# Performance work log

Hardware: AMD Instinct MI355X
Metric: run time of the kernel (lower is better)

Reference implementation:

```python
"""Hybrid diffusion / flow-matching backbone layer over latent tokens with a context prefix.

Each layer runs two token mixers as parallel head groups (Hymba-style) on the same
adaLN-modulated RMSNorm input:
  * differential attention (Diff-Transformer): 8 heads, two softmax maps per head,
    weights = softmax(q1 k1^T) - lambda * softmax(q2 k2^T), per-head RMSNorm, * (1 - lambda_init)
  * multi-head latent attention (DeepSeek-V3): 8 heads, low-rank q and kv compression,
    decoupled rotary key shared across heads
Both are fed by ONE combined input projection and merged by concatenation into ONE output
projection. The channel mixer is a gated MLP whose gate branch passes a centred depthwise
convolution (width 3) before SiLU. Latent positions use 2-D axial rotary embeddings
(row = t // GRID_W, col = t % GRID_W); context tokens carry no position. Context tokens
share all layer weights, are modulated by c_ctx, and read only context tokens; latent
queries attend in one softmax to all context keys plus all latent keys (bidirectional).

Inputs:  x (BATCH, SEQ, D_MODEL), c (BATCH, D_MODEL), ctx (BATCH, CTX_LEN, D_MODEL), c_ctx (D_MODEL,),
         per-layer parameters stacked on a leading DEPTH axis.
Output:  latent stream (BATCH, SEQ, D_MODEL) after the final RMSNorm.
"""
import math
import jax, jax.numpy as jnp
from jax import lax

D_MODEL = 2048
BATCH = 4
SEQ = 2048
DEPTH = 1

CTX_LEN = 256
GRID_W = 64

HEAD_DIM = 128
DA_HEADS = 8
DA_HALF = HEAD_DIM // 2
MLA_HEADS = 8
MLA_NOPE = 128
MLA_ROPE = 64
MLA_V = 128
Q_RANK = 384
KV_RANK = 256
ROPE_DIM = 64
ROPE_BASE = 10000.0
D_FF = 5632
CONV_W = 3
N_MOD = 6
EPS = 1e-6
Q_BLOCK = 128

DA_WIDTH = DA_HEADS * HEAD_DIM
MLA_WIDTH = MLA_HEADS * MLA_V
MIX_WIDTH = DA_WIDTH + MLA_WIDTH
MLA_QK = MLA_NOPE + MLA_ROPE
IN_WIDTH = 3 * DA_WIDTH + Q_RANK + KV_RANK + MLA_ROPE
DA_SCALE = 1.0 / math.sqrt(DA_HALF)
MLA_SCALE = 1.0 / math.sqrt(MLA_QK)


def _rmsnorm(x, w):
    xf = x.astype(jnp.float32)
    y = xf * lax.rsqrt(jnp.mean(xf * xf, axis=-1, keepdims=True) + EPS)
    return y.astype(x.dtype) * w


def _modulate(h, shift, scale):
    return h * (1.0 + scale) + shift


def _axial_rope_tables(n_tokens):
    rows = n_tokens // GRID_W
    row = jnp.broadcast_to(jnp.arange(rows)[:, None], (rows, GRID_W)).reshape(-1).astype(jnp.float32)
    col = jnp.broadcast_to(jnp.arange(GRID_W)[None, :], (rows, GRID_W)).reshape(-1).astype(jnp.float32)
    nf = ROPE_DIM // 4
    inv = ROPE_BASE ** (-jnp.arange(nf, dtype=jnp.float32) / nf)
    ang_r = row[:, None] * inv
    ang_c = col[:, None] * inv
    return (jnp.cos(ang_r), jnp.sin(ang_r), jnp.cos(ang_c), jnp.sin(ang_c))


def _rot(x, cos, sin):
    cos = cos.astype(x.dtype)
    sin = sin.astype(x.dtype)
    x1, x2 = jnp.split(x, 2, axis=-1)
    return jnp.concatenate([x1 * cos - x2 * sin, x2 * cos + x1 * sin], axis=-1)


def _axial_rope(x, tabs):
    cos_r, sin_r, cos_c, sin_c = tabs
    xr, xc = jnp.split(x, 2, axis=-1)
    return jnp.concatenate([_rot(xr, cos_r, sin_r), _rot(xc, cos_c, sin_c)], axis=-1)


def _mixer_inputs(h, tabs, w_in, q_norm_w, kv_norm_w, w_uq, w_ukv):
    """Combined input projection partitioned among the head groups; tabs=None for context."""
    B, T, _ = h.shape
    p = h @ w_in
    o1, o2, o3 = DA_WIDTH, 2 * DA_WIDTH, 3 * DA_WIDTH
    o4 = o3 + Q_RANK
    o5 = o4 + KV_RANK

    def heads(a, n):
        return a.reshape(B, T, n, -1).transpose(0, 2, 1, 3)

    q_da = heads(p[..., :o1], DA_HEADS)
    k_da = heads(p[..., o1:o2], DA_HEADS)
    v_da = heads(p[..., o2:o3], DA_HEADS)
    c_q = _rmsnorm(p[..., o3:o4], q_norm_w)
    c_kv = _rmsnorm(p[..., o4:o5], kv_norm_w)
    k_rope = p[..., o5:][:, None]
    q_mla = heads(c_q @ w_uq, MLA_HEADS)
    kv = heads(c_kv @ w_ukv, MLA_HEADS)
    q_nope, q_rope = q_mla[..., :MLA_NOPE], q_mla[..., MLA_NOPE:]
    k_nope, v_mla = kv[..., :MLA_NOPE], kv[..., MLA_NOPE:]
    if tabs is not None:
        q_da = jnp.concatenate([_axial_rope(q_da[..., :DA_HALF], tabs), _axial_rope(q_da[..., DA_HALF:], tabs)], -1)
        k_da = jnp.concatenate([_axial_rope(k_da[..., :DA_HALF], tabs), _axial_rope(k_da[..., DA_HALF:], tabs)], -1)
        q_rope = _axial_rope(q_rope, tabs)
        k_rope = _axial_rope(k_rope, tabs)
    q_mla = jnp.concatenate([q_nope, q_rope], axis=-1)
    k_mla = jnp.concatenate([k_nope, jnp.broadcast_to(k_rope, (B, MLA_HEADS, T, MLA_ROPE))], axis=-1)
    return q_da, k_da, v_da, q_mla, k_mla, v_mla


def _diff_attend(q, k, v, lam):
    q1, q2 = jnp.split(q, 2, axis=-1)
    k1, k2 = jnp.split(k, 2, axis=-1)
    s1 = jnp.einsum('bhqd,bhkd->bhqk', q1, k1).astype(jnp.float32) * DA_SCALE
    s2 = jnp.einsum('bhqd,bhkd->bhqk', q2, k2).astype(jnp.float32) * DA_SCALE
    w = jax.nn.softmax(s1, axis=-1) - lam * jax.nn.softmax(s2, axis=-1)
    return jnp.einsum('bhqk,bhkd->bhqd', w.astype(v.dtype), v)


def _softmax_attend(q, k, v, scale):
    s = jnp.einsum('bhqd,bhkd->bhqk', q, k).astype(jnp.float32) * scale
    p = jax.nn.softmax(s, axis=-1)
    return jnp.einsum('bhqk,bhkd->bhqd', p.astype(v.dtype), v)


def _sweep(block_fn, q):
    """Apply block_fn to consecutive 128-query blocks of q (B, H, S, d)."""
    B, H, S, d = q.shape
    nb = S // Q_BLOCK
    qb = q.reshape(B, H, nb, Q_BLOCK, d).transpose(2, 0, 1, 3, 4)
    out = lax.map(block_fn, qb)
    return out.transpose(1, 2, 0, 3, 4).reshape(B, H, S, out.shape[-1])


def _merge_heads(o_da, o_mla, subln_w, lambda_init):
    o_da = _rmsnorm(o_da, subln_w) * (1.0 - lambda_init)
    B, _, T, _ = o_da.shape
    o_da = o_da.transpose(0, 2, 1, 3).reshape(B, T, DA_WIDTH)
    o_mla = o_mla.transpose(0, 2, 1, 3).reshape(B, T, MLA_WIDTH)
    return jnp.concatenate([o_da, o_mla], axis=-1)


def _conv_ffn(h, w_up, conv_w, conv_b, w_down):
    g, u = jnp.split(h @ w_up, 2, axis=-1)
    T = g.shape[1]
    pad = CONV_W // 2
    gp = jnp.pad(g, ((0, 0), (pad, pad), (0, 0)))
    g = sum(gp[:, j:j + T] * conv_w[j] for j in range(CONV_W)) + conv_b
    return (jax.nn.silu(g) * u) @ w_down


def setup_inputs(seed: int = 0) -> dict:
    key = jax.random.key(seed)
    ks = jax.random.split(key, 24)
    f32 = jnp.float32

    def nrm(k, shape, fan_in, gain=1.0):
        return (gain * fan_in ** -0.5) * jax.random.normal(k, shape, f32)

    def gain(k, shape):
        return 1.0 + 0.05 * jax.random.normal(k, shape, f32)

    L = DEPTH
    return {
        "x": jax.random.normal(ks[0], (BATCH, SEQ, D_MODEL), f32),
        "c": jax.random.normal(ks[1], (BATCH, D_MODEL), f32),
        "ctx": jax.random.normal(ks[2], (BATCH, CTX_LEN, D_MODEL), f32),
        "c_ctx": jax.random.normal(ks[3], (D_MODEL,), f32),
        "w_ada": nrm(ks[4], (L, D_MODEL, N_MOD * D_MODEL), D_MODEL, 0.5),
        "b_ada": 0.02 * jax.random.normal(ks[5], (L, N_MOD * D_MODEL), f32),
        "norm1_w": gain(ks[6], (L, D_MODEL)),
        "w_in": nrm(ks[7], (L, D_MODEL, IN_WIDTH), D_MODEL),
        "q_norm_w": gain(ks[8], (L, Q_RANK)),
        "kv_norm_w": gain(ks[9], (L, KV_RANK)),
        "w_uq": nrm(ks[10], (L, Q_RANK, MLA_HEADS * MLA_QK), Q_RANK),
        "w_ukv": nrm(ks[11], (L, KV_RANK, MLA_HEADS * (MLA_NOPE + MLA_V)), KV_RANK),
        "lambda_q1": 0.1 * jax.random.normal(ks[12], (L, DA_HALF), f32),
        "lambda_k1": 0.1 * jax.random.normal(ks[13], (L, DA_HALF), f32),
        "lambda_q2": 0.1 * jax.random.normal(ks[14], (L, DA_HALF), f32),
        "lambda_k2": 0.1 * jax.random.normal(ks[15], (L, DA_HALF), f32),
        "subln_w": gain(ks[16], (L, HEAD_DIM)),
        "w_o": nrm(ks[17], (L, MIX_WIDTH, D_MODEL), MIX_WIDTH),
        "norm2_w": gain(ks[18], (L, D_MODEL)),
        "w_up": nrm(ks[19], (L, D_MODEL, 2 * D_FF), D_MODEL),
        "conv_w": nrm(ks[20], (L, CONV_W, D_FF), CONV_W),
        "conv_b": 0.02 * jax.random.normal(ks[21], (L, D_FF), f32),
        "w_down": nrm(ks[22], (L, D_FF, D_MODEL), D_FF),
        "final_w": gain(ks[23], (D_MODEL,)),
    }


def reference(x, c, ctx, c_ctx, w_ada, b_ada, norm1_w, w_in, q_norm_w, kv_norm_w, w_uq, w_ukv,
              lambda_q1, lambda_k1, lambda_q2, lambda_k2, subln_w, w_o, norm2_w, w_up,
              conv_w, conv_b, w_down, final_w):
    B, S, D = x.shape
    tabs = _axial_rope_tables(S)
    xc = jnp.broadcast_to(ctx, ctx.shape)
    sc_ = jax.nn.silu(c)
    scc = jax.nn.silu(c_ctx)
    for l in range(DEPTH):
        mod_x = (sc_ @ w_ada[l] + b_ada[l])[:, None, :]
        mod_c = (scc @ w_ada[l] + b_ada[l])[None, None, :]
        sh1, s1, g1, sh2, s2, g2 = jnp.split(mod_x, N_MOD, axis=-1)
        sh1c, s1c, g1c, sh2c, s2c, g2c = jnp.split(mod_c, N_MOD, axis=-1)
        lambda_init = 0.8 - 0.6 * math.exp(-0.3 * l)
        lam = (jnp.exp(jnp.sum(lambda_q1[l].astype(jnp.float32) * lambda_k1[l].astype(jnp.float32)))
               - jnp.exp(jnp.sum(lambda_q2[l].astype(jnp.float32) * lambda_k2[l].astype(jnp.float32)))
               + lambda_init)
        proj = (w_in[l], q_norm_w[l], kv_norm_w[l], w_uq[l], w_ukv[l])

        h = _modulate(_rmsnorm(x, norm1_w[l]), sh1, s1)
        hc = _modulate(_rmsnorm(xc, norm1_w[l]), sh1c, s1c)
        q_da, k_da, v_da, q_mla, k_mla, v_mla = _mixer_inputs(h, tabs, *proj)
        qc_da, kc_da, vc_da, qc_mla, kc_mla, vc_mla = _mixer_inputs(hc, None, *proj)
        k_da_all = jnp.concatenate([kc_da, k_da], axis=2)
        v_da_all = jnp.concatenate([vc_da, v_da], axis=2)
        k_mla_all = jnp.concatenate([kc_mla, k_mla], axis=2)
        v_mla_all = jnp.concatenate([vc_mla, v_mla], axis=2)
        o_da = _sweep(lambda qb: _diff_attend(qb, k_da_all, v_da_all, lam), q_da)
        o_mla = _sweep(lambda qb: _softmax_attend(qb, k_mla_all, v_mla_all, MLA_SCALE), q_mla)
        x = x + g1 * (_merge_heads(o_da, o_mla, subln_w[l], lambda_init) @ w_o[l])

        h2 = _modulate(_rmsnorm(x, norm2_w[l]), sh2, s2)
        x = x + g2 * _conv_ffn(h2, w_up[l], conv_w[l], conv_b[l], w_down[l])

        if l < DEPTH - 1:
            oc_da = _diff_attend(qc_da, kc_da, vc_da, lam)
            oc_mla = _softmax_attend(qc_mla, kc_mla, vc_mla, MLA_SCALE)
            xc = xc + g1c * (_merge_heads(oc_da, oc_mla, subln_w[l], lambda_init) @ w_o[l])
            hc2 = _modulate(_rmsnorm(xc, norm2_w[l]), sh2c, s2c)
            xc = xc + g2c * _conv_ffn(hc2, w_up[l], conv_w[l], conv_b[l], w_down[l])
    return _rmsnorm(x, final_w)
```

## Files before the change

### kernel.hip

```cpp
#include <hip/hip_runtime.h>
#include <hip/hip_cooperative_groups.h>
#include <cstdio>
#include <cstdint>
namespace cg = cooperative_groups;

#define LAS __attribute__((address_space(3)))
#define DI __device__ __forceinline__
typedef unsigned short bf16_t;
typedef short bf16x8 __attribute__((ext_vector_type(8)));
typedef short s16x4 __attribute__((ext_vector_type(4)));
typedef float f32x2 __attribute__((ext_vector_type(2)));
typedef float f32x4 __attribute__((ext_vector_type(4)));
typedef float f32x16 __attribute__((ext_vector_type(16)));
typedef unsigned u32x4 __attribute__((ext_vector_type(4)));
typedef unsigned u32x2 __attribute__((ext_vector_type(2)));
typedef __bf16 bf2_t __attribute__((ext_vector_type(2)));

constexpr int DM = 2048, NBATCH = 4, SEQ = 2048, CTXL = 256, NKEY = SEQ + CTXL;
constexpr int ML = NBATCH * SEQ, MC = NBATCH * CTXL, MT = ML + MC;
constexpr int INW = 3776, INWP = 3840, QRANK = 384, KVRANK = 256, DFF = 5632, NMODC = 6 * DM;
constexpr float EPS = 1e-6f;
constexpr size_t MiB = 1024 * 1024;
constexpr size_t WS_WIN = 0, WS_WUQ = 15 * MiB, WS_WUKV = 17 * MiB, WS_WO = 18 * MiB, WS_WUP = 26 * MiB, WS_WDN = 70 * MiB;
constexpr size_t WS_SMALL = 92 * MiB, WS_MOD = WS_SMALL, WS_ROPE = WS_SMALL + 256 * 1024, WS_SSQ = WS_SMALL + 512 * 1024;
constexpr size_t SSQ_BYTES = (size_t)(ML + MT) * 4;
constexpr size_t WS_BAR = WS_SSQ + 72 * 1024;
constexpr size_t WS_X1 = 93 * MiB, WS_H = 157 * MiB, WS_O1 = WS_H, WS_T = 193 * MiB;
constexpr size_t WS_QDA = WS_T, WS_KDA = WS_T + 16 * MiB, WS_VDA = WS_T + 34 * MiB, WS_CQ = WS_T + 52 * MiB, WS_CKV = WS_T + 58 * MiB,
                 WS_KR = WS_T + 63 * MiB, WS_QMLA = WS_T + 65 * MiB, WS_KVM = WS_T + 89 * MiB, WS_MRG = WS_T + 125 * MiB;
constexpr size_t WS_G = WS_T, WS_U = WS_T + 88 * MiB, WS_END = WS_T + 176 * MiB;
constexpr int LDS_MAIN = 131072, LDS_BYTES = LDS_MAIN + 64;
#ifndef PROBE_DUP
#define PROBE_DUP -1
#endif

DI unsigned pk2(float lo, float hi) { f32x2 v = {lo, hi}; bf2_t b = __builtin_convertvector(v, bf2_t); return __builtin_bit_cast(unsigned, b); }
DI float bflo(unsigned u) { return __builtin_bit_cast(float, u << 16); }
DI float bfhi(unsigned u) { return __builtin_bit_cast(float, u & 0xffff0000u); }
DI int tid_fresh() { int t = threadIdx.x; asm volatile("" : "+v"(t)); return t; }
DI float wave_sum(float v) {
#pragma unroll
    for (int o = 1; o < 64; o <<= 1) v += __shfl_xor(v, o);
    return v;
}

namespace pg8 {
constexpr int BM = 256, BK = 64, HALF = 128, HTB = HALF * BK * 2, STAGE_BYTES = 8 * HTB, NXCD = 8, WGM = 8;
DI int lds_byte(int r, int c) { const int st = (r >> 4) * 2 + (c >> 5), rr = r & 15, cc = c & 31, ob = rr * 64 + cc * 2; return st * 1024 + (ob ^ (((ob >> 9) & 1) << 5)); }
DI void stage_rc(int b, int& R, int& C) { const int st = b / 1024, sb = b % 1024, swz = sb ^ (((sb >> 9) & 1) << 5); R = (st >> 1) * 16 + swz / 64; C = (st & 1) * 32 + (swz % 64) / 2; }
DI int perm32(int rho) { const int n = rho >> 4, i = rho & 15; return 8 * (i >> 2) + 4 * n + (i & 3); }
struct Unit { int pm, pn; };
struct Gemm { const bf16_t* A; const bf16_t* Bt; int M, N, K; };
struct StaticOrder {
    int nM, nN, nwg, G, c;
    DI void init(int M, int N, int G_, int c_) { nM = M / BM; nN = N / BM; nwg = nM * nN; G = G_; c = c_; }
    DI bool next(int i, Unit& u) const {
        const long L = (long)i * G + c; if (L >= nwg) return false;
        int wgid = (int)L; { const int q = nwg / NXCD, r = nwg % NXCD, xcd = wgid % NXCD, off = wgid / NXCD; wgid = (xcd < r ? xcd * (q + 1) : r * (q + 1) + (xcd - r) * q) + off; }
        const int nig = WGM * nN, gid = wgid / nig, fm = gid * WGM, gsz = (nM - fm) < WGM ? (nM - fm) : WGM;
        u.pm = fm + ((wgid % nig) % gsz); u.pn = (wgid % nig) / gsz; return true;
    }
};

template <class Epi, class Sched, bool ALIGN_EPI>
DI void gemm_phase(LAS unsigned char* lds, const Gemm g, const Sched& S, const Epi& E) {
    const int tid = tid_fresh(), wid = __builtin_amdgcn_readfirstlane(tid >> 6), lane = tid & 63, wr = wid >> 2, wc = wid & 3, fr = lane & 15, fq = lane >> 4;
    const int K = g.K, nt = K / BK;
    unsigned voffA[2], voffB[2];
#pragma unroll
    for (int i = 0; i < 2; ++i) { int R, C; stage_rc(tid * 16 + i * 8192, R, C); const int Rb = Epi::PERM ? ((R & ~31) + perm32(R & 31)) : R;
        voffA[i] = (unsigned)(R * K + C) * 2u; voffB[i] = (unsigned)(Rb * K + C) * 2u; }
    const size_t kstep = (size_t)(BK * 2);
    const size_t hstep = (size_t)HALF * K * 2;
    const size_t tstep = 2 * hstep;
    const unsigned ldsw = (unsigned)wid * 1024u;
    const int aoff = lds_byte(wr * 64 + fr, fq * 8), boff = lds_byte(wc * 32 + fr, fq * 8);
#define PG8_SA(b, h) (((b) * 2 + (h)) * HTB)
#define PG8_SB(b, h) ((4 + (b) * 2 + (h)) * HTB)
#define PG8_STAGE(bufoff, gbase, voff) do { _Pragma("unroll") for (int _i = 0; _i < 2; ++_i) \
        __builtin_amdgcn_global_load_lds((const unsigned*)((const char*)(gbase) + (voff)[_i]), (LAS unsigned*)(lds + (bufoff) + ldsw + _i * 8192), 16, 0, 0); } while (0)
#define PG8_LDA(dst, b, h) do { _Pragma("unroll") for (int m = 0; m < 4; ++m) _Pragma("unroll") for (int k = 0; k < 2; ++k) dst[m][k] = *(const LAS bf16x8*)(lds + PG8_SA(b, h) + aoff + m * 2048 + k * 1024); } while (0)
#define PG8_LDB(dst, b, h) do { _Pragma("unroll") for (int n = 0; n < 2; ++n) _Pragma("unroll") for (int k = 0; k < 2; ++k) dst[n][k] = *(const LAS bf16x8*)(lds + PG8_SB(b, h) + boff + n * 2048 + k * 1024); } while (0)
#define PG8_MMA(ai, bj, At, Bt) do { __builtin_amdgcn_s_setprio(1); _Pragma("unroll") for (int m = 0; m < 4; ++m) _Pragma("unroll") for (int n = 0; n < 2; ++n) _Pragma("unroll") for (int k = 0; k < 2; ++k) \
// ... 137 lines not shown
                    if (gi >= 4) { const int t = row & 2047; const int pos = (gi == 5) ? (t & 63) : (t >> 6); rope4(v0, v1, rope + pos * 16 + 4 * fq); }
                    store_bf16_pair(qmla + (size_t)row * 1536 + cb, fq, v0, v1);
                    asm volatile("" ::: "memory");
                }
        }
    }
};
struct EpiKv {
    static constexpr bool PERM = false;
    bf16_t* kvm; const float* ssq_kv;
    DI void operator()(const f32x4 (&acc)[2][2][4][2], const Unit& u, int wr, int wc, int fr, int fq) const {
        const bool latent = u.pm < 32;
#pragma unroll
        for (int bj = 0; bj < 2; ++bj) {
            const int cb = u.pn * 256 + bj * 128 + wc * 32;
#pragma unroll
            for (int ai = 0; ai < 2; ++ai)
#pragma unroll
                for (int m = 0; m < 4; ++m) {
                    const int row = u.pm * 256 + ai * 128 + wr * 64 + m * 16 + fr;
                    const float rstd = rsqrtf(ssq_kv[row] * (1.0f / KVRANK) + EPS);
                    int b, t; if (latent) { b = row >> 11; t = row & 2047; } else { b = (row - ML) >> 8; t = (row - ML) & 255; }
                    const int keyrow = b * NKEY + (latent ? CTXL + t : t);
                    const f32x4 v0 = acc[ai][bj][m][0] * rstd, v1 = acc[ai][bj][m][1] * rstd;
                    store_bf16_pair(kvm + (size_t)keyrow * 2048 + cb, fq, v0, v1);
                    asm volatile("" ::: "memory");
                }
        }
    }
};
struct EpiRes {
    static constexpr bool PERM = false;
    const float* base; const float* gate; float* out;
    DI void operator()(const f32x4 (&acc)[2][2][4][2], const Unit& u, int wr, int wc, int fr, int fq) const {
        const int b = u.pm >> 3;
#pragma unroll
        for (int bj = 0; bj < 2; ++bj)
#pragma unroll
            for (int n = 0; n < 2; ++n) {
                const int col = u.pn * 256 + bj * 128 + wc * 32 + n * 16 + 4 * fq;
                const f32x4 gv = *(const f32x4*)(gate + (size_t)b * NMODC + col);
#pragma unroll
                for (int ai = 0; ai < 2; ++ai)
#pragma unroll
                    for (int m = 0; m < 4; ++m) {
                        const int row = u.pm * 256 + ai * 128 + wr * 64 + m * 16 + fr;
                        const size_t off = (size_t)row * DM + col;
                        const f32x4 bs = *(const f32x4*)(base + off);
                        *(f32x4*)(out + off) = bs + gv * acc[ai][bj][m][n];
                    }
            }
    }
};
struct EpiUp {
    static constexpr bool PERM = false;
    bf16_t *gbuf, *ubuf;
    DI void operator()(const f32x4 (&acc)[2][2][4][2], const Unit& u, int wr, int wc, int fr, int fq) const {
        const bool isg = u.pn < 22;
        bf16_t* basep = isg ? gbuf : ubuf;
        const int ct = (isg ? u.pn : u.pn - 22) * 256;
#pragma unroll
        for (int bj = 0; bj < 2; ++bj) {
            const int cb = ct + bj * 128 + wc * 32;
#pragma unroll
            for (int ai = 0; ai < 2; ++ai)
#pragma unroll
                for (int m = 0; m < 4; ++m) {
                    const int row = u.pm * 256 + ai * 128 + wr * 64 + m * 16 + fr;
                    store_bf16_pair(basep + (size_t)row * DFF + cb, fq, acc[ai][bj][m][0], acc[ai][bj][m][1]);
                }
        }
    }
};

DI s16x4 tr_read(LAS const unsigned char* p) { return __builtin_bit_cast(s16x4, __builtin_amdgcn_ds_read_tr16_b64_v4i16((LAS s16x4*)p)); }

template <int DQK>
DI void attn_pass(LAS unsigned char* lds, const bf16_t* qrow, const bf16_t* K0, int ldk0, const bf16_t* K1, int ldk1, const bf16_t* V, int ldv,
                  float cexp, f32x16 (&o)[4], float& lsum_out) {
    constexpr int KST = (DQK + 8) * 2, VST = 320, KBUF = 64 * KST, VBUF = 64 * VST, NKC = DQK / 8, KCH = (64 * NKC) / 512, NKK = DQK / 16, NT = NKEY / 64;
    const int tid = tid_fresh(), lane = tid & 63, r = lane & 31, h = lane >> 5;
    bf16x8 qf[NKK];
#pragma unroll
    for (int kk = 0; kk < NKK; ++kk) qf[kk] = *(const bf16x8*)(qrow + 16 * kk + 8 * h);
#pragma unroll
    for (int d = 0; d < 4; ++d)
#pragma unroll
        for (int i = 0; i < 16; ++i) o[d][i] = 0.f;
    float mrun = -INFINITY, lsum = 0.f;
    u32x4 kreg[KCH], vreg[2];
    constexpr int NC0 = (DQK == 64) ? 8 : 16, KCH0 = (64 * NC0) / 512;
    unsigned ksrc[KCH]; int kdst[KCH];
#pragma unroll
    for (int i = 0; i < KCH; ++i) {
        if (i < KCH0) { const int ci = tid + 512 * i, key = ci / NC0, c8 = ci % NC0; ksrc[i] = (unsigned)(key * ldk0 + 8 * c8); kdst[i] = key * KST + c8 * 16; }
        else { const int key = tid >> 3, c8 = tid & 7; ksrc[i] = (unsigned)(key * ldk1 + 8 * c8); kdst[i] = key * KST + (16 + c8) * 16; }
    }
    unsigned vsrc[2]; int vdst[2];
#pragma unroll
    for (int i = 0; i < 2; ++i) { const int ci = tid + 512 * i, key = ci >> 4, c8 = ci & 15; vsrc[i] = (unsigned)(key * ldv + 8 * c8); vdst[i] = 2 * KBUF + key * VST + c8 * 16; }
#define AT_GLOAD(t) do { const bf16_t* k0t = K0 + (size_t)(t) * 64 * ldk0; const bf16_t* k1t = K1 + (size_t)(t) * 64 * ldk1; const bf16_t* vt = V + (size_t)(t) * 64 * ldv; \
                         _Pragma("unroll") for (int i = 0; i < KCH; ++i) kreg[i] = *(const u32x4*)((i < KCH0 ? k0t : k1t) + ksrc[i]); \
                         _Pragma("unroll") for (int i = 0; i < 2; ++i) vreg[i] = *(const u32x4*)(vt + vsrc[i]); } while (0)
#define AT_LSTORE(kb_, vb_) do { _Pragma("unroll") for (int i = 0; i < KCH; ++i) *(LAS u32x4*)(lds + (kb_) * KBUF + kdst[i]) = kreg[i]; \
                          _Pragma("unroll") for (int i = 0; i < 2; ++i) *(LAS u32x4*)(lds + (vb_) * VBUF + vdst[i]) = vreg[i]; } while (0)
#define AT_PV(vb_) do { _Pragma("unroll") for (int ks = 0; ks < 4; ++ks) { const bf16x8 pf = __builtin_bit_cast(bf16x8, pprev[ks]); \
            _Pragma("unroll") for (int d = 0; d < 4; ++d) { LAS const unsigned char* ap = lds + (vb_) * VBUF + voff + (16 * ks) * VST + d * 64; \
                const s16x4 lo = tr_read(ap), hi = tr_read(ap + 8 * VST); const bf16x8 vf = __builtin_shufflevector(lo, hi, 0, 1, 2, 3, 4, 5, 6, 7); \
                o[d] = __builtin_amdgcn_mfma_f32_32x32x16_bf16(vf, pf, o[d], 0, 0, 0); } } } while (0)
    const int koff = r * KST + 16 * h;
    const int i16 = lane & 15, q4 = i16 >> 2, p4 = i16 & 3, blk = (lane >> 4) & 1;
    const int voff = 2 * KBUF + (4 * h + q4) * VST + 32 * blk + 8 * p4;
    u32x4 pprev[4];
#pragma unroll
    for (int ks = 0; ks < 4; ++ks) pprev[ks] = (u32x4){0u, 0u, 0u, 0u};
    AT_GLOAD(0); AT_LSTORE(0, 0); __syncthreads();
    int vb_prev = 2, vb_cur = 0, vb_next = 1;
#pragma unroll 1
    for (int t = 0; t < NT; ++t) {
        const int b = t & 1;
        f32x16 st[2];
#pragma unroll
        for (int kb = 0; kb < 2; ++kb) {
// ... 113 lines not shown
        const int qr = b * SEQ + qb * 256 + wave * 32 + r;
        f32x16 o[4]; float l;
        const bf16_t* qrow = QMLA + (size_t)qr * 1536 + hd * 192;
        const bf16_t* Kb = KVM + (size_t)b * NKEY * 2048 + hd * 256;
        const bf16_t* Krp = KR + (size_t)b * NKEY * 64;
        const float c = 0.07216878364870323f * LOG2E;
        attn_pass<192>(lds, qrow, Kb, 2048, Krp, 64, Kb + 128, 2048, c, o, l);
        const float inv = 1.0f / l;
        bf16_t* orow = MRG + (size_t)qr * 2048 + 1024 + hd * 128;
#pragma unroll
        for (int d = 0; d < 4; ++d)
#pragma unroll
            for (int g = 0; g < 4; ++g) { const int dv = 32 * d + 8 * g + 4 * h;
                u32x2 pw; pw.x = pk2(o[d][4 * g] * inv, o[d][4 * g + 1] * inv); pw.y = pk2(o[d][4 * g + 2] * inv, o[d][4 * g + 3] * inv);
                *(u32x2*)(orow + dv) = pw; }
    }
}

DI void ada_unit(LAS unsigned char* lds, const Ptrs& P, int u) {
    const int tid = threadIdx.x, lane = tid & 63, wave = tid >> 6;
    LAS float* sc = (LAS float*)lds; LAS float* red = (LAS float*)(lds + 40960);
    const float* c = P.in[1]; const float* cc = P.in[3]; const float* w_ada = P.in[4]; const float* b_ada = P.in[5];
    float* MOD = (float*)(P.ws + WS_MOD);
    for (int idx = tid; idx < 5 * DM; idx += 512) { const float v = idx < 4 * DM ? c[idx] : cc[idx - 4 * DM]; sc[idx] = v / (1.0f + __expf(-v)); }
    __syncthreads();
    const int cgp = tid & 15, rg = tid >> 4;
    float acc[5][4];
#pragma unroll
    for (int rr = 0; rr < 5; ++rr)
#pragma unroll
        for (int j = 0; j < 4; ++j) acc[rr][j] = 0.f;
    const float* wp = w_ada + (size_t)rg * NMODC + 64 * u + 4 * cgp;
#pragma unroll 8
    for (int i = 0; i < 64; ++i) {
        const f32x4 w = *(const f32x4*)(wp + (size_t)i * 32 * NMODC);
        const int k = rg + 32 * i;
#pragma unroll
        for (int rr = 0; rr < 5; ++rr) { const float s = sc[rr * DM + k];
#pragma unroll
            for (int j = 0; j < 4; ++j) acc[rr][j] += s * w[j]; }
    }
#pragma unroll
    for (int rr = 0; rr < 5; ++rr)
#pragma unroll
        for (int j = 0; j < 4; ++j) { float a = acc[rr][j]; a += __shfl_xor(a, 16); a += __shfl_xor(a, 32); if (lane < 16) red[(wave * 16 + lane) * 20 + rr * 4 + j] = a; }
    __syncthreads();
    if (tid < 320) { const int cg2 = tid / 20, rj = tid % 20, rr = rj >> 2, j = rj & 3; float s = 0.f;
#pragma unroll
        for (int w = 0; w < 8; ++w) s += red[(w * 16 + cg2) * 20 + rj];
        const int col = 64 * u + 4 * cg2 + j; MOD[(size_t)rr * NMODC + col] = s + b_ada[col]; }
    __syncthreads();
}

DI void transpose_unit(LAS unsigned char* lds, const float* W, int K, int N, bf16_t* Wt, int n0, int k0, const float* kscale) {
    const int tid = tid_fresh();
    LAS float* sf = (LAS float*)lds;
    if (n0 >= N) {
#pragma unroll
        for (int i = 0; i < 2; ++i) { const int idx = tid + 512 * i, kc = idx & 15, n = idx >> 4; *(u32x4*)(Wt + (size_t)(n0 + n) * K + k0 + 8 * kc) = (u32x4){0u, 0u, 0u, 0u}; }
        return;
    }
#pragma unroll
    for (int i = 0; i < 4; ++i) { const int idx = tid + 512 * i, kr = idx >> 4, c4 = idx & 15;
        f32x4 v = *(const f32x4*)(W + (size_t)(k0 + kr) * N + n0 + 4 * c4);
        if (kscale) v = v * kscale[k0 + kr];
#pragma unroll
        for (int j = 0; j < 4; ++j) sf[kr * 65 + 4 * c4 + j] = v[j]; }
    __syncthreads();
#pragma unroll
    for (int i = 0; i < 2; ++i) { const int idx = tid + 512 * i, kc = idx & 15, n = idx >> 4;
        float f[8];
#pragma unroll
        for (int j = 0; j < 8; ++j) f[j] = sf[(8 * kc + j) * 65 + n];
        u32x4 w; w.x = pk2(f[0], f[1]); w.y = pk2(f[2], f[3]); w.z = pk2(f[4], f[5]); w.w = pk2(f[6], f[7]);
        *(u32x4*)(Wt + (size_t)(n0 + n) * K + k0 + 8 * kc) = w; }
    __syncthreads();
}

DI void p0_phase(LAS unsigned char* lds, const Ptrs& P) {
    unsigned char* ws = P.ws;
    constexpr int U_ADA = 192, U_ROPE = 1;
    constexpr int T0 = 60 * 16, T1 = 24 * 3, T2 = 32 * 2;
    constexpr int NU = U_ADA + U_ROPE + T0 + T1 + T2;
    for (int u = blockIdx.x; u < NU; u += gridDim.x) {
        if (u < U_ADA) { ada_unit(lds, P, u); continue; }
        if (u == U_ADA) {
            f32x2* rope = (f32x2*)(ws + WS_ROPE);
            for (int idx = threadIdx.x; idx < 1024; idx += 512) { const int pos = idx >> 4, i = idx & 15;
                const double inv = pow(10000.0, -(double)i / 16.0); const double ang = (double)pos * (double)(float)inv;
                rope[idx] = (f32x2){(float)cos(ang), (float)sin(ang)}; }
            continue;
        }
        int v = u - U_ADA - U_ROPE;
        if (v < T0) { transpose_unit(lds, P.in[7], DM, INW, (bf16_t*)(ws + WS_WIN), (v % 60) * 64, (v / 60) * 128, nullptr); continue; } v -= T0;
        if (v < T1) { transpose_unit(lds, P.in[10], QRANK, 1536, (bf16_t*)(ws + WS_WUQ), (v % 24) * 64, (v / 24) * 128, P.in[8]); continue; } v -= T1;
        transpose_unit(lds, P.in[11], KVRANK, 2048, (bf16_t*)(ws + WS_WUKV), (v % 32) * 64, (v / 32) * 128, P.in[9]);
    }
}
DI void convert_wo_wup(LAS unsigned char* lds, const Ptrs& P, int idx, int nblk) {
    unsigned char* ws = P.ws;
    constexpr int T3 = 32 * 16, T4 = 176 * 16;
    for (int v = idx; v < T3 + T4; v += nblk) {
        if (v < T3) transpose_unit(lds, P.in[17], DM, DM, (bf16_t*)(ws + WS_WO), (v % 32) * 64, (v / 32) * 128, nullptr);
        else { const int w = v - T3; transpose_unit(lds, P.in[19], DM, 2 * DFF, (bf16_t*)(ws + WS_WUP), (w % 176) * 64, (w / 176) * 128, nullptr); }
    }
}
DI void convert_wdown(LAS unsigned char* lds, const Ptrs& P, int idx, int nblk) {
    constexpr int T5 = 32 * 44;
    for (int v = idx; v < T5; v += nblk) transpose_unit(lds, P.in[22], DFF, DM, (bf16_t*)(P.ws + WS_WDN), (v % 32) * 64, (v / 32) * 128, nullptr);
}

DI void norm_mod_phase(const float* X, const float* XC, int nrows, const float* nw, const float* MOD, int shift_idx, int scale_idx, bf16_t* H) {
    const int tf = tid_fresh(), lane = tf & 63, wave = tf >> 6;
    for (int row = blockIdx.x * 8 + wave; row < nrows; row += gridDim.x * 8) {
        const float* xr = row < ML ? X + (size_t)row * DM : XC + (size_t)(row - ML) * DM;
        const int mb = row < ML ? (row >> 11) : 4;
        const float* sh = MOD + (size_t)mb * NMODC + shift_idx * DM; const float* scl = MOD + (size_t)mb * NMODC + scale_idx * DM;
        f32x4 v[8]; float ss = 0.f;
#pragma unroll
        for (int i = 0; i < 8; ++i) { v[i] = *(const f32x4*)(xr + 4 * (lane + 64 * i)); ss += (v[i][0] * v[i][0] + v[i][1] * v[i][1]) + (v[i][2] * v[i][2] + v[i][3] * v[i][3]); }
        ss = wave_sum(ss);
        const float rstd = rsqrtf(ss * (1.0f / DM) + EPS);
#pragma unroll
        for (int i = 0; i < 8; ++i) { const int col = 4 * (lane + 64 * i);
            const f32x4 w = *(const f32x4*)(nw + col), s = *(const f32x4*)(scl + col), t = *(const f32x4*)(sh + col);
            const f32x4 y = (v[i] * rstd) * w * (s + 1.0f) + t;
            u32x2 pw; pw.x = pk2(y[0], y[1]); pw.y = pk2(y[2], y[3]);
            *(u32x2*)(H + (size_t)row * DM + col) = pw; }
    }
}
DI void final_norm_phase(const float* xin, float* out, const float* fw) {
    const int tf = tid_fresh(), lane = tf & 63, wave = tf >> 6;
    for (int row = blockIdx.x * 8 + wave; row < ML; row += gridDim.x * 8) {
        const float* xr = xin + (size_t)row * DM; float* orow = out + (size_t)row * DM;
        f32x4 v[8]; float ss = 0.f;
#pragma unroll
        for (int i = 0; i < 8; ++i) { v[i] = *(const f32x4*)(xr + 4 * (lane + 64 * i)); ss += (v[i][0] * v[i][0] + v[i][1] * v[i][1]) + (v[i][2] * v[i][2] + v[i][3] * v[i][3]); }
        ss = wave_sum(ss);
        const float rstd = rsqrtf(ss * (1.0f / DM) + EPS);
#pragma unroll
        for (int i = 0; i < 8; ++i) { const int col = 4 * (lane + 64 * i); const f32x4 w = *(const f32x4*)(fw + col); *(f32x4*)(orow + col) = (v[i] * rstd) * w; }
    }
}
DI void unpack8(const u32x4& w, float (&f)[8]) { f[0] = bflo(w.x); f[1] = bfhi(w.x); f[2] = bflo(w.y); f[3] = bfhi(w.y); f[4] = bflo(w.z); f[5] = bfhi(w.z); f[6] = bflo(w.w); f[7] = bfhi(w.w); }
DI void act_phase(const bf16_t* G, const bf16_t* U, bf16_t* OUT, int nrows, const float* conv_w, const float* conv_b) {
    constexpr int NCC = DFF / 8, RCH = 16; const int TOTAL = (nrows / RCH) * NCC;
    for (int item = blockIdx.x * 512 + tid_fresh(); item < TOTAL; item += gridDim.x * 512) {
        const int cc = item % NCC, rc = item / NCC, t0 = rc * RCH, f = cc * 8;
        float w0[8], w1[8], w2[8], bb[8];
#pragma unroll
        for (int j = 0; j < 8; j += 4) { const f32x4 a = *(const f32x4*)(conv_w + f + j), b = *(const f32x4*)(conv_w + DFF + f + j), c = *(const f32x4*)(conv_w + 2 * DFF + f + j), d = *(const f32x4*)(conv_b + f + j);
#pragma unroll
            for (int q = 0; q < 4; ++q) { w0[j + q] = a[q]; w1[j + q] = b[q]; w2[j + q] = c[q]; bb[j + q] = d[q]; } }
        float prev[8], cur[8], nxt[8], uu[8];
        const bf16_t* gp = G + (size_t)t0 * DFF + f; const bf16_t* up = U + (size_t)t0 * DFF + f; bf16_t* op = OUT + (size_t)t0 * DFF + f;
        if (t0 & 2047) unpack8(*(const u32x4*)(gp - DFF), prev); else {
#pragma unroll
            for (int j = 0; j < 8; ++j) prev[j] = 0.f; }
        unpack8(*(const u32x4*)gp, cur);
#pragma unroll 4
        for (int i = 0; i < RCH; ++i) {
            const int t = t0 + i;
            if ((t & 2047) != 2047) unpack8(*(const u32x4*)(gp + (size_t)(i + 1) * DFF), nxt); else {
#pragma unroll
                for (int j = 0; j < 8; ++j) nxt[j] = 0.f; }
            unpack8(*(const u32x4*)(up + (size_t)i * DFF), uu);
            float a[8];
#pragma unroll
            for (int j = 0; j < 8; ++j) { const float z = w0[j] * prev[j] + w1[j] * cur[j] + w2[j] * nxt[j] + bb[j]; a[j] = z / (1.0f + __expf(-z)) * uu[j]; prev[j] = cur[j]; cur[j] = nxt[j]; }
            u32x4 w; w.x = pk2(a[0], a[1]); w.y = pk2(a[2], a[3]); w.z = pk2(a[4], a[5]); w.w = pk2(a[6], a[7]);
            *(u32x4*)(op + (size_t)i * DFF) = w;
        }
    }
}


#define XB_TMO      128
#define XB_XCNT(j)  (256  + 64 * (j))
#define XB_XSUB(j)  (1280 + 64 * (j))
#define XB_XGEN(j)  (2304 + 64 * (j))
#define XB_TOP      3328
#define XB_TOPGEN   3392
#define XCD_BAR_WORDS 3456
#define XB_SPIN_CAP (1u << 22)
DI unsigned xb_ld(unsigned* p)              { return __hip_atomic_load(p, __ATOMIC_RELAXED, __HIP_MEMORY_SCOPE_AGENT); }
DI unsigned xb_add(unsigned* p, unsigned v) { return __hip_atomic_fetch_add(p, v, __ATOMIC_RELAXED, __HIP_MEMORY_SCOPE_AGENT); }
DI unsigned xb_xcc_id() { return (unsigned)__builtin_amdgcn_s_getreg((3 << 11) | 20) & 0xFu; }
#define XB_SPIN(cond, bar) do { unsigned _sp = 0; while (cond) { __builtin_amdgcn_s_sleep(1); \
    if ((++_sp & 255u) == 0u) { if (xb_ld(&(bar)[XB_TMO])) break; if (_sp > XB_SPIN_CAP) { atomicAdd(&(bar)[XB_TMO], 1u); break; } } } } while (0)
struct XcdBarrier { unsigned* bar; unsigned x; volatile LAS unsigned* st; };
DI XcdBarrier xcd_barrier_post(unsigned* bar, volatile LAS unsigned* st) {
    XcdBarrier b; b.bar = bar; b.x = xb_xcc_id(); b.st = st;
    if (threadIdx.x == 0) (void)xb_add(&bar[XB_XCNT(b.x)], 1u);
    return b;
}
DI void xcd_barrier_complete(unsigned* bar, unsigned x, unsigned& nloc, unsigned& nx) {
    const unsigned G = gridDim.x * gridDim.y * gridDim.z;
    unsigned sum, cnt, mine, sp = 0u;
    for (;;) {
        sum = 0u; cnt = 0u; mine = 0u;
#pragma unroll
        for (unsigned j = 0; j < 16; ++j) { const unsigned c = xb_ld(&bar[XB_XCNT(j)]); sum += c; cnt += (c > 0u) ? 1u : 0u; mine = (j == x) ? c : mine; }
        if (sum == G) break;
        __builtin_amdgcn_s_sleep(1);
        if ((++sp & 255u) == 0u) { if (xb_ld(&bar[XB_TMO])) break; if (sp > XB_SPIN_CAP) { atomicAdd(&bar[XB_TMO], 1u); break; } }
    }
    nloc = mine > 0u ? mine : 1u; nx = cnt > 0u ? cnt : 1u;
}
DI void xcd_barrier(const XcdBarrier& b) {
    asm volatile("s_waitcnt vmcnt(0)" ::: "memory");
    __syncthreads();
    if (threadIdx.x == 0) {
        unsigned* bar = b.bar;
        __builtin_amdgcn_s_waitcnt(0);
        unsigned nloc = b.st[0], nx = b.st[1];
        if (nloc == 0u) { xcd_barrier_complete(bar, b.x, nloc, nx); b.st[0] = nloc; b.st[1] = nx; }
        const unsigned old = xb_add(&bar[XB_XSUB(b.x)], 1u);
        const unsigned gen = old / nloc;
        if (old + 1u == (gen + 1u) * nloc) {
            __builtin_amdgcn_fence(__ATOMIC_RELEASE, "agent");
            asm volatile("s_waitcnt vmcnt(0)" ::: "memory");
            const unsigned og = xb_add(&bar[XB_TOP], 1u);
            const unsigned tg = og / nx;
            if (og + 1u == (tg + 1u) * nx) xb_add(&bar[XB_TOPGEN], 1u);
            else XB_SPIN(xb_ld(&bar[XB_TOPGEN]) == tg, bar);
            __builtin_amdgcn_fence(__ATOMIC_ACQUIRE, "agent");
            xb_add(&bar[XB_XGEN(b.x)], 1u);
            asm volatile("s_waitcnt vmcnt(0)" ::: "memory");
// ... 39 lines not shown
    GRID_SYNC();
    {
        pg8::Gemm g{H, (const bf16_t*)(ws + WS_WIN), MT, INWP, DM}; pg8::StaticOrder S; S.init(MT, INWP, G, cid);
        EpiIn E{(bf16_t*)(ws + WS_QDA), (bf16_t*)(ws + WS_KDA), (bf16_t*)(ws + WS_VDA), (bf16_t*)(ws + WS_CQ), (bf16_t*)(ws + WS_CKV), (bf16_t*)(ws + WS_KR), SSQQ, SSQKV, ROPE, true};
        pg8::gemm_phase<EpiIn, pg8::StaticOrder, true>(lds, g, S, E);
#if PROBE_DUP == 2
        E.do_ssq = false; pg8::gemm_phase<EpiIn, pg8::StaticOrder, true>(lds, g, S, E);
#endif
        { const int rem = S.nwg % G; if (rem == 0) convert_wo_wup(lds, P, cid, G); else if (cid >= rem) convert_wo_wup(lds, P, cid - rem, G - rem); }
    }
    GRID_SYNC();
    {
        pg8::Gemm g{(const bf16_t*)(ws + WS_CQ), (const bf16_t*)(ws + WS_WUQ), ML, 1536, QRANK}; pg8::StaticOrder S; S.init(ML, 1536, G, cid);
        EpiQmla E{(bf16_t*)(ws + WS_QMLA), SSQQ, ROPE};
        pg8::gemm_phase<EpiQmla, pg8::StaticOrder, true>(lds, g, S, E);
#if PROBE_DUP == 3 || PROBE_DUP == 35
        pg8::gemm_phase<EpiQmla, pg8::StaticOrder, true>(lds, g, S, E);
#endif
    }
    {
        pg8::Gemm g{(const bf16_t*)(ws + WS_CKV), (const bf16_t*)(ws + WS_WUKV), MT, 2048, KVRANK}; pg8::StaticOrder S; S.init(MT, 2048, G, (cid + 64) % G);
        EpiKv E{(bf16_t*)(ws + WS_KVM), SSQKV};
        pg8::gemm_phase<EpiKv, pg8::StaticOrder, true>(lds, g, S, E);
#if PROBE_DUP == 3 || PROBE_DUP == 35
        pg8::gemm_phase<EpiKv, pg8::StaticOrder, true>(lds, g, S, E);
#endif
    }
    GRID_SYNC();
    attention_phase(lds, P);
#if PROBE_DUP == 41
    attention_phase(lds, P);
#endif
    attention_mla_phase(lds, P);
#if PROBE_DUP == 42
    attention_mla_phase(lds, P);
#endif
    GRID_SYNC();
    {
        pg8::Gemm g{(const bf16_t*)(ws + WS_MRG), (const bf16_t*)(ws + WS_WO), ML, DM, DM}; pg8::StaticOrder S; S.init(ML, DM, G, cid);
        EpiRes E{P.in[0], MOD + 2 * DM, X1};
        pg8::gemm_phase<EpiRes, pg8::StaticOrder, true>(lds, g, S, E);
#if PROBE_DUP == 5 || PROBE_DUP == 35
        pg8::gemm_phase<EpiRes, pg8::StaticOrder, true>(lds, g, S, E);
#endif
    }
    GRID_SYNC();
    norm_mod_phase(X1, nullptr, ML, P.in[18], MOD, 3, 4, H);
#if PROBE_DUP == 6 || PROBE_DUP == 16
    norm_mod_phase(X1, nullptr, ML, P.in[18], MOD, 3, 4, H);
#endif
    GRID_SYNC();
    {
        pg8::Gemm g{H, (const bf16_t*)(ws + WS_WUP), ML, 2 * DFF, DM}; pg8::StaticOrder S; S.init(ML, 2 * DFF, G, cid);
        EpiUp E{(bf16_t*)(ws + WS_G), (bf16_t*)(ws + WS_U)};
        pg8::gemm_phase<EpiUp, pg8::StaticOrder, true>(lds, g, S, E);
#if PROBE_DUP == 7
        pg8::gemm_phase<EpiUp, pg8::StaticOrder, true>(lds, g, S, E);
#endif
        { const int rem = S.nwg % G; if (rem == 0) convert_wdown(lds, P, cid, G); else if (cid >= rem) convert_wdown(lds, P, cid - rem, G - rem); }
    }
    GRID_SYNC();
#if PROBE_DUP == 8
    act_phase((const bf16_t*)(ws + WS_G), (const bf16_t*)(ws + WS_U), (bf16_t*)ws, 6144, P.in[20], P.in[21]);
#endif
    act_phase((const bf16_t*)(ws + WS_G), (const bf16_t*)(ws + WS_U), (bf16_t*)(ws + WS_U), ML, P.in[20], P.in[21]);
    GRID_SYNC();
    {
        pg8::Gemm g{(const bf16_t*)(ws + WS_U), (const bf16_t*)(ws + WS_WDN), ML, DM, DFF}; pg8::StaticOrder S; S.init(ML, DM, G, cid);
        EpiRes E{X1, MOD + 5 * DM, P.out};
        pg8::gemm_phase<EpiRes, pg8::StaticOrder, true>(lds, g, S, E);
#if PROBE_DUP == 9
        pg8::gemm_phase<EpiRes, pg8::StaticOrder, true>(lds, g, S, E);
#endif
    }
    GRID_SYNC();
#if PROBE_DUP == 10
    final_norm_phase(P.out, (float*)ws, P.in[23]);
#endif
    final_norm_phase(P.out, P.out, P.in[23]);
}

extern "C" void kernel_launch(void* const* d_in, const int* in_sizes, int n_in, void* d_out, int out_size, void* d_ws, size_t ws_size, hipStream_t stream) {
    static int grid_blocks = 0;
    if (grid_blocks == 0) {
        if (n_in != 24 || out_size != ML * DM || ws_size < WS_END) { fprintf(stderr, "kernel_launch: unexpected shapes (n_in %d out %d ws %zu, need %zu)\n", n_in, out_size, ws_size, (size_t)WS_END); grid_blocks = -1; return; }
        int dev = 0, cus = 0, per_cu = 0;
        (void)hipGetDevice(&dev);
        (void)hipDeviceGetAttribute(&cus, hipDeviceAttributeMultiprocessorCount, dev);
        if (hipFuncSetAttribute((const void*)fwd_megakernel, hipFuncAttributeMaxDynamicSharedMemorySize, LDS_BYTES) != hipSuccess) { fprintf(stderr, "kernel_launch: hipFuncSetAttribute failed\n"); grid_blocks = -1; return; }
        if (hipOccupancyMaxActiveBlocksPerMultiprocessor(&per_cu, (const void*)fwd_megakernel, 512, LDS_BYTES) != hipSuccess || per_cu < 1) { fprintf(stderr, "kernel_launch: occupancy query failed (%d)\n", per_cu); grid_blocks = -1; return; }
        grid_blocks = cus;
    }
    if (grid_blocks < 0) return;
    (void)hipMemsetAsync((unsigned char*)d_ws + WS_SSQ, 0, (WS_BAR - WS_SSQ) + XCD_BAR_WORDS * 4, stream);
    Ptrs p{};
    for (int i = 0; i < 24; ++i) p.in[i] = (const float*)d_in[i];
    p.out = (float*)d_out; p.ws = (unsigned char*)d_ws;
    void* args[] = {&p};
    hipError_t e = hipLaunchCooperativeKernel((const void*)fwd_megakernel, dim3(grid_blocks), dim3(512), args, LDS_BYTES, stream);
    if (e != hipSuccess) fprintf(stderr, "cooperative launch failed: %s (grid %d)\n", hipGetErrorString(e), grid_blocks);
}
```

Before: 1.264 ms.

## Fuse depthwise conv and SiLU gating into up-projection GEMM epilogue

The up-projection weight columns are interleaved so each output tile holds matching gate and up columns. The epilogue then applies the width-3 token convolution using lane shuffles, plus SiLU and the gate multiply, and writes the bf16 activation directly. Tile-boundary rows are computed instead in a small fixup phase from fp32 gate/up values the epilogue saves. This drops the full bf16 gate/up write and reread of the separate activation pass, at the cost of a heavier epilogue, extra shuffles and a small boundary scratch buffer.

```diff
diff --git a/kernel.hip b/kernel.hip
--- a/kernel.hip
+++ b/kernel.hip
@@ -28,7 +28,7 @@
 constexpr size_t WS_X1 = 93 * MiB, WS_H = 157 * MiB, WS_O1 = WS_H, WS_T = 193 * MiB;
 constexpr size_t WS_QDA = WS_T, WS_KDA = WS_T + 16 * MiB, WS_VDA = WS_T + 34 * MiB, WS_CQ = WS_T + 52 * MiB, WS_CKV = WS_T + 58 * MiB,
                  WS_KR = WS_T + 63 * MiB, WS_QMLA = WS_T + 65 * MiB, WS_KVM = WS_T + 89 * MiB, WS_MRG = WS_T + 125 * MiB;
-constexpr size_t WS_G = WS_T, WS_U = WS_T + 88 * MiB, WS_END = WS_T + 176 * MiB;
+constexpr size_t WS_GS = WS_T, WS_US = WS_T + 12 * MiB, WS_U = WS_T + 88 * MiB, WS_END = WS_T + 176 * MiB;
 constexpr int LDS_MAIN = 131072, LDS_BYTES = LDS_MAIN + 64;
 #ifndef PROBE_DUP
 #define PROBE_DUP -1
@@ -272,23 +272,43 @@
             }
     }
 };
-struct EpiUp {
+struct EpiUpAct {
     static constexpr bool PERM = false;
-    bf16_t *gbuf, *ubuf;
+    bf16_t* act; float* gs; float* us; const float* conv_w; const float* conv_b;
     DI void operator()(const f32x4 (&acc)[2][2][4][2], const Unit& u, int wr, int wc, int fr, int fq) const {
-        const bool isg = u.pn < 22;
-        bf16_t* basep = isg ? gbuf : ubuf;
-        const int ct = (isg ? u.pn : u.pn - 22) * 256;
-#pragma unroll
-        for (int bj = 0; bj < 2; ++bj) {
-            const int cb = ct + bj * 128 + wc * 32;
-#pragma unroll
-            for (int ai = 0; ai < 2; ++ai)
+        const int lane = fq * 16 + fr;
+        const int up_src = (fr > 0) ? lane - 1 : lane + 15, dn_src = (fr < 15) ? lane + 1 : lane - 15;
+#pragma unroll
+        for (int n = 0; n < 2; ++n) {
+            const int f = u.pn * 128 + wc * 32 + n * 16 + 4 * fq;
+            const f32x4 w0 = *(const f32x4*)(conv_w + f), w1 = *(const f32x4*)(conv_w + DFF + f), w2 = *(const f32x4*)(conv_w + 2 * DFF + f), bb = *(const f32x4*)(conv_b + f);
+#pragma unroll
+            for (int ai = 0; ai < 2; ++ai) {
+                const int base = u.pm * 256 + ai * 128 + wr * 64, span = base >> 6;
+                f32x4 tu[4], td[4];
+#pragma unroll
+                for (int m = 0; m < 4; ++m)
+#pragma unroll
+                    for (int j = 0; j < 4; ++j) { tu[m][j] = __shfl(acc[ai][0][m][n][j], up_src); td[m][j] = __shfl(acc[ai][0][m][n][j], dn_src); }
 #pragma unroll
                 for (int m = 0; m < 4; ++m) {
-                    const int row = u.pm * 256 + ai * 128 + wr * 64 + m * 16 + fr;
-                    store_bf16_pair(basep + (size_t)row * DFF + cb, fq, acc[ai][bj][m][0], acc[ai][bj][m][1]);
+                    const f32x4 g = acc[ai][0][m][n], uu = acc[ai][1][m][n];
+                    const f32x4 zero = {0.f, 0.f, 0.f, 0.f};
+                    const f32x4 upv = (fr == 0) ? (m > 0 ? tu[m > 0 ? m - 1 : 0] : zero) : tu[m];
+                    const f32x4 dnv = (fr == 15) ? (m < 3 ? td[m < 3 ? m + 1 : 3] : zero) : td[m];
+                    const f32x4 z = w0 * upv + w1 * g + w2 * dnv + bb;
+                    f32x4 a;
+#pragma unroll
+                    for (int j = 0; j < 4; ++j) a[j] = z[j] * __builtin_amdgcn_rcpf(1.0f + __expf(-z[j])) * uu[j];
+                    const bool edge = (m == 0 && fr == 0) || (m == 3 && fr == 15);
+                    if (!edge) { u32x2 pw; pw.x = pk2(a[0], a[1]); pw.y = pk2(a[2], a[3]); *(u32x2*)(act + (size_t)(base + 16 * m + fr) * DFF + f) = pw; }
                 }
+                if (fr < 2) *(f32x4*)(gs + (size_t)(span * 4 + fr) * DFF + f) = acc[ai][0][0][n];
+                if (fr >= 14) *(f32x4*)(gs + (size_t)(span * 4 + 2 + (fr - 14)) * DFF + f) = acc[ai][0][3][n];
+                if (fr == 0) *(f32x4*)(us + (size_t)(span * 2) * DFF + f) = acc[ai][1][0][n];
+                if (fr == 15) *(f32x4*)(us + (size_t)(span * 2 + 1) * DFF + f) = acc[ai][1][3][n];
+                asm volatile("" ::: "memory");
+            }
         }
     }
 };
@@ -508,12 +528,13 @@
     __syncthreads();
 }
 
-DI void transpose_unit(LAS unsigned char* lds, const float* W, int K, int N, bf16_t* Wt, int n0, int k0, const float* kscale) {
+DI void transpose_unit(LAS unsigned char* lds, const float* W, int K, int N, bf16_t* Wt, int n0, int k0, const float* kscale, int n0d = -1) {
+    if (n0d < 0) n0d = n0;
     const int tid = tid_fresh();
     LAS float* sf = (LAS float*)lds;
     if (n0 >= N) {
 #pragma unroll
-        for (int i = 0; i < 2; ++i) { const int idx = tid + 512 * i, kc = idx & 15, n = idx >> 4; *(u32x4*)(Wt + (size_t)(n0 + n) * K + k0 + 8 * kc) = (u32x4){0u, 0u, 0u, 0u}; }
+        for (int i = 0; i < 2; ++i) { const int idx = tid + 512 * i, kc = idx & 15, n = idx >> 4; *(u32x4*)(Wt + (size_t)(n0d + n) * K + k0 + 8 * kc) = (u32x4){0u, 0u, 0u, 0u}; }
         return;
     }
 #pragma unroll
@@ -529,7 +550,7 @@
 #pragma unroll
         for (int j = 0; j < 8; ++j) f[j] = sf[(8 * kc + j) * 65 + n];
         u32x4 w; w.x = pk2(f[0], f[1]); w.y = pk2(f[2], f[3]); w.z = pk2(f[4], f[5]); w.w = pk2(f[6], f[7]);
-        *(u32x4*)(Wt + (size_t)(n0 + n) * K + k0 + 8 * kc) = w; }
+        *(u32x4*)(Wt + (size_t)(n0d + n) * K + k0 + 8 * kc) = w; }
     __syncthreads();
 }
 
@@ -558,7 +579,8 @@
     constexpr int T3 = 32 * 16, T4 = 176 * 16;
     for (int v = idx; v < T3 + T4; v += nblk) {
         if (v < T3) transpose_unit(lds, P.in[17], DM, DM, (bf16_t*)(ws + WS_WO), (v % 32) * 64, (v / 32) * 128, nullptr);
-        else { const int w = v - T3; transpose_unit(lds, P.in[19], DM, 2 * DFF, (bf16_t*)(ws + WS_WUP), (w % 176) * 64, (w / 176) * 128, nullptr); }
+        else { const int w = v - T3; const int c = (w % 176) * 64; const int cc = c < DFF ? c : c - DFF; const int nd = 256 * (cc >> 7) + (cc & 127) + (c < DFF ? 0 : 128);
+               transpose_unit(lds, P.in[19], DM, 2 * DFF, (bf16_t*)(ws + WS_WUP), c, (w / 176) * 128, nullptr, nd); }
     }
 }
 DI void convert_wdown(LAS unsigned char* lds, const Ptrs& P, int idx, int nblk) {
@@ -598,38 +620,26 @@
         for (int i = 0; i < 8; ++i) { const int col = 4 * (lane + 64 * i); const f32x4 w = *(const f32x4*)(fw + col); *(f32x4*)(orow + col) = (v[i] * rstd) * w; }
     }
 }
-DI void unpack8(const u32x4& w, float (&f)[8]) { f[0] = bflo(w.x); f[1] = bfhi(w.x); f[2] = bflo(w.y); f[3] = bfhi(w.y); f[4] = bflo(w.z); f[5] = bfhi(w.z); f[6] = bflo(w.w); f[7] = bfhi(w.w); }
-DI void act_phase(const bf16_t* G, const bf16_t* U, bf16_t* OUT, int nrows, const float* conv_w, const float* conv_b) {
-    constexpr int NCC = DFF / 8, RCH = 16; const int TOTAL = (nrows / RCH) * NCC;
+DI void act_fixup_phase(const float* GS, const float* US, bf16_t* ACT, const float* conv_w, const float* conv_b) {
+    constexpr int NF4 = DFF / 4, NSPAN = ML / 64, TOTAL = NSPAN * 2 * NF4;
     for (int item = blockIdx.x * 512 + tid_fresh(); item < TOTAL; item += gridDim.x * 512) {
-        const int cc = item % NCC, rc = item / NCC, t0 = rc * RCH, f = cc * 8;
-        float w0[8], w1[8], w2[8], bb[8];
-#pragma unroll
-        for (int j = 0; j < 8; j += 4) { const f32x4 a = *(const f32x4*)(conv_w + f + j), b = *(const f32x4*)(conv_w + DFF + f + j), c = *(const f32x4*)(conv_w + 2 * DFF + f + j), d = *(const f32x4*)(conv_b + f + j);
-#pragma unroll
-            for (int q = 0; q < 4; ++q) { w0[j + q] = a[q]; w1[j + q] = b[q]; w2[j + q] = c[q]; bb[j + q] = d[q]; } }
-        float prev[8], cur[8], nxt[8], uu[8];
-        const bf16_t* gp = G + (size_t)t0 * DFF + f; const bf16_t* up = U + (size_t)t0 * DFF + f; bf16_t* op = OUT + (size_t)t0 * DFF + f;
-        if (t0 & 2047) unpack8(*(const u32x4*)(gp - DFF), prev); else {
-#pragma unroll
-            for (int j = 0; j < 8; ++j) prev[j] = 0.f; }
-        unpack8(*(const u32x4*)gp, cur);
-#pragma unroll 4
-        for (int i = 0; i < RCH; ++i) {
-            const int t = t0 + i;
-            if ((t & 2047) != 2047) unpack8(*(const u32x4*)(gp + (size_t)(i + 1) * DFF), nxt); else {
-#pragma unroll
-                for (int j = 0; j < 8; ++j) nxt[j] = 0.f; }
-            unpack8(*(const u32x4*)(up + (size_t)i * DFF), uu);
-            float a[8];
-#pragma unroll
-            for (int j = 0; j < 8; ++j) { const float z = w0[j] * prev[j] + w1[j] * cur[j] + w2[j] * nxt[j] + bb[j]; a[j] = z / (1.0f + __expf(-z)) * uu[j]; prev[j] = cur[j]; cur[j] = nxt[j]; }
-            u32x4 w; w.x = pk2(a[0], a[1]); w.y = pk2(a[2], a[3]); w.z = pk2(a[4], a[5]); w.w = pk2(a[6], a[7]);
-            *(u32x4*)(op + (size_t)i * DFF) = w;
-        }
-    }
-}
-
+        const int f = (item % NF4) * 4, sd = (item / NF4) & 1, span = item / (2 * NF4);
+        const int row = span * 64 + (sd ? 63 : 0);
+        const f32x4 zero = {0.f, 0.f, 0.f, 0.f};
+        f32x4 up, cur, dn, uu;
+        if (sd == 0) { up = (row & 2047) ? *(const f32x4*)(GS + (size_t)((span - 1) * 4 + 3) * DFF + f) : zero; cur = *(const f32x4*)(GS + (size_t)(span * 4) * DFF + f);
+                       dn = *(const f32x4*)(GS + (size_t)(span * 4 + 1) * DFF + f); uu = *(const f32x4*)(US + (size_t)(span * 2) * DFF + f); }
+        else { up = *(const f32x4*)(GS + (size_t)(span * 4 + 2) * DFF + f); cur = *(const f32x4*)(GS + (size_t)(span * 4 + 3) * DFF + f);
+               dn = ((row & 2047) != 2047) ? *(const f32x4*)(GS + (size_t)((span + 1) * 4) * DFF + f) : zero; uu = *(const f32x4*)(US + (size_t)(span * 2 + 1) * DFF + f); }
+        const f32x4 w0 = *(const f32x4*)(conv_w + f), w1 = *(const f32x4*)(conv_w + DFF + f), w2 = *(const f32x4*)(conv_w + 2 * DFF + f), bb = *(const f32x4*)(conv_b + f);
+        const f32x4 z = w0 * up + w1 * cur + w2 * dn + bb;
+        f32x4 a;
+#pragma unroll
+        for (int j = 0; j < 4; ++j) a[j] = z[j] / (1.0f + __expf(-z[j])) * uu[j];
+        u32x2 pw; pw.x = pk2(a[0], a[1]); pw.y = pk2(a[2], a[3]);
+        *(u32x2*)(ACT + (size_t)row * DFF + f) = pw;
+    }
+}
 
 #define XB_TMO      128
 #define XB_XCNT(j)  (256  + 64 * (j))
@@ -775,18 +785,15 @@
     GRID_SYNC();
     {
         pg8::Gemm g{H, (const bf16_t*)(ws + WS_WUP), ML, 2 * DFF, DM}; pg8::StaticOrder S; S.init(ML, 2 * DFF, G, cid);
-        EpiUp E{(bf16_t*)(ws + WS_G), (bf16_t*)(ws + WS_U)};
-        pg8::gemm_phase<EpiUp, pg8::StaticOrder, true>(lds, g, S, E);
+        EpiUpAct E{(bf16_t*)(ws + WS_U), (float*)(ws + WS_GS), (float*)(ws + WS_US), P.in[20], P.in[21]};
+        pg8::gemm_phase<EpiUpAct, pg8::StaticOrder, true>(lds, g, S, E);
 #if PROBE_DUP == 7
-        pg8::gemm_phase<EpiUp, pg8::StaticOrder, true>(lds, g, S, E);
+        pg8::gemm_phase<EpiUpAct, pg8::StaticOrder, true>(lds, g, S, E);
 #endif
         { const int rem = S.nwg % G; if (rem == 0) convert_wdown(lds, P, cid, G); else if (cid >= rem) convert_wdown(lds, P, cid - rem, G - rem); }
     }
     GRID_SYNC();
-#if PROBE_DUP == 8
-    act_phase((const bf16_t*)(ws + WS_G), (const bf16_t*)(ws + WS_U), (bf16_t*)ws, 6144, P.in[20], P.in[21]);
-#endif
-    act_phase((const bf16_t*)(ws + WS_G), (const bf16_t*)(ws + WS_U), (bf16_t*)(ws + WS_U), ML, P.in[20], P.in[21]);
+    act_fixup_phase((const float*)(ws + WS_GS), (const float*)(ws + WS_US), (bf16_t*)(ws + WS_U), P.in[20], P.in[21]);
     GRID_SYNC();
     {
         pg8::Gemm g{(const bf16_t*)(ws + WS_U), (const bf16_t*)(ws + WS_WDN), ML, DM, DFF}; pg8::StaticOrder S; S.init(ML, DM, G, cid);
```

New measurement: 1.186 ms. 6.1% less time.
